# Optimization experiments

Hardware: AMD Instinct MI355X
Metric: run time of the kernel (lower is better)

The kernel has to match this reference:

```python
"""Two-layer hybrid decoder trunk with sandwich RMSNorm.

Layer 0 (even): one combined input projection feeds two parallel head groups,
  A = chunked gated DeltaNet (short causal conv on q/k/v, per-head decay, delta rule)
  B = S5-style complex-diagonal SSM (groups of 16 channels -> 64 complex states, ZOH,
      associative scan, Re(C x) + D u, GELU + half-GLU).
  Each group output is multiplied by its own SiLU gate path; outputs are concatenated
  and sent through one output projection.
Layer 1 (odd): short gated convolution mixer C, y = B * conv3(C * h), SiLU gate path,
  output projection.
Every sub-layer: x <- x + RMSNorm_post(mixer(RMSNorm_pre(x))).
Input x: (BATCH, SEQ, D_MODEL) float32. Output: (BATCH, SEQ, D_MODEL).
"""
import math
import jax
import jax.numpy as jnp
from jax import lax
import numpy as np

D_MODEL = 1024
BATCH = 2
SEQ = 8192
DEPTH = 2

N_EVEN = (DEPTH + 1) // 2
N_ODD = DEPTH // 2
RMS_EPS = 1e-6

GDN_HEADS = 8
GDN_DK = 128
GDN_DV = 128
GDN_CONV = 4
GDN_CHUNK = 64
GDN_QK = GDN_HEADS * GDN_DK
GDN_V = GDN_HEADS * GDN_DV

S5_WIDTH = D_MODEL
S5_GROUP = 16
S5_GROUPS = S5_WIDTH // S5_GROUP
S5_STATE = 64
S5_MIN_NEG = 1e-4

EVEN_SIZES = (2 * GDN_QK + GDN_V, GDN_V, GDN_HEADS, GDN_HEADS, S5_WIDTH, S5_WIDTH)
EVEN_PROJ = sum(EVEN_SIZES)
EVEN_MIX = GDN_V + S5_WIDTH

SC_WIDTH = 2 * D_MODEL
SC_CONV = 3


def rms_norm(x, w):
    xf = x.astype(jnp.float32)
    xf = xf * lax.rsqrt(jnp.mean(xf * xf, axis=-1, keepdims=True) + RMS_EPS)
    return (xf * w.astype(jnp.float32)).astype(x.dtype)


def l2_normalize(x):
    return x * lax.rsqrt(jnp.sum(x * x, axis=-1, keepdims=True) + RMS_EPS)


def causal_dwconv(x, w):
    k, c = w.shape
    return lax.conv_general_dilated(
        x, w[:, None, :], window_strides=(1,), padding=[(k - 1, 0)],
        dimension_numbers=("NWC", "WIO", "NWC"), feature_group_count=c)


def split_cols(t, sizes):
    idx = [int(i) for i in np.cumsum(sizes)[:-1]]
    return jnp.split(t, idx, axis=-1)


def gated_delta_rule_chunked(q, k, v, beta, g):
    """q,k: (B,S,H,Dk)  v: (B,S,H,Dv)  beta,g: (B,S,H) float32; g is log-decay (<=0).
    S_t = exp(g_t) S_{t-1} (I - beta_t k_t k_t^T) + beta_t k_t v_t^T,  o_t = S_t^T q_t."""
    bsz, s, h, dk = q.shape
    dv = v.shape[-1]
    c = GDN_CHUNK
    n = s // c

    def to_chunks(t):
        t = t.reshape((bsz, n, c, h) + t.shape[3:])
        return jnp.moveaxis(t, 3, 1)

    q, k, v, beta, g = (to_chunks(t) for t in (q, k, v, beta, g))
    gc = jnp.cumsum(g, axis=-1)
    causal = jnp.tril(jnp.ones((c, c), dtype=bool))
    strict = jnp.tril(jnp.ones((c, c), dtype=bool), -1)
    decay = jnp.exp(jnp.where(causal, gc[..., :, None] - gc[..., None, :], -jnp.inf))
    kb = k * beta[..., None]
    lower = jnp.where(strict, jnp.einsum("bhncd,bhnmd->bhncm", kb, k) * decay, 0.0)
    eye = jnp.eye(c, dtype=jnp.float32)
    rhs = jnp.concatenate([v * beta[..., None], kb * jnp.exp(gc)[..., None]], axis=-1)
    sol = lax.linalg.triangular_solve(lower + eye, rhs, left_side=True, lower=True,
                                      unit_diagonal=True)
    u_c, w_c = sol[..., :dv], sol[..., dv:]
    attn = jnp.einsum("bhncd,bhnmd->bhncm", q, k) * decay
    q_dec = q * jnp.exp(gc)[..., None]
    k_dec = k * jnp.exp(gc[..., -1:] - gc)[..., None]
    g_last = jnp.exp(gc[..., -1])

    def step(state, xs):
        q_n, a_n, u_n, w_n, k_n, gl_n = xs
        v_new = u_n - jnp.einsum("bhcd,bhde->bhce", w_n, state)
        o_n = (jnp.einsum("bhcd,bhde->bhce", q_n, state)
               + jnp.einsum("bhcm,bhme->bhce", a_n, v_new))
        state = state * gl_n[..., None, None] + jnp.einsum("bhcd,bhce->bhde", k_n, v_new)
        return state, o_n

    xs = tuple(jnp.moveaxis(t, 2, 0) for t in (q_dec, attn, u_c, w_c, k_dec, g_last))
    state0 = jnp.zeros((bsz, h, dk, dv), jnp.float32)
    _, o = lax.scan(step, state0, xs)
    return o.transpose(1, 0, 3, 2, 4).reshape(bsz, s, h, dv)


def _complex_affine_combine(e1, e2):
    a1r, a1i, b1r, b1i = e1
    a2r, a2i, b2r, b2i = e2
    return (a2r * a1r - a2i * a1i,
            a2r * a1i + a2i * a1r,
            a2r * b1r - a2i * b1i + b2r,
            a2r * b1i + a2i * b1r + b2i)


def s5_ssm(u, lam_re, lam_im, b_re, b_im, c_re, c_im, log_dt, d):
    """u: (B,S,W). Per group g: x_t = Abar x_{t-1} + Bbar u_t (complex, 64 states),
    y_t = Re(C x_t) + D u_t."""
    bsz, s, _ = u.shape
    f32 = jnp.float32
    uf = u.astype(f32).reshape(bsz, s, S5_GROUPS, S5_GROUP)
    lr = jnp.minimum(lam_re.astype(f32), -S5_MIN_NEG)
    li = lam_im.astype(f32)
    dt = jnp.exp(log_dt.astype(f32))[:, None]
    mag = jnp.exp(lr * dt)
    ab_re = mag * jnp.cos(li * dt)
    ab_im = mag * jnp.sin(li * dt)
    den = lr * lr + li * li
    nr, ni = ab_re - 1.0, ab_im
    f_re = (nr * lr + ni * li) / den
    f_im = (ni * lr - nr * li) / den
    br, bi = b_re.astype(f32), b_im.astype(f32)
    bb_re = f_re[..., None] * br - f_im[..., None] * bi
    bb_im = f_re[..., None] * bi + f_im[..., None] * br
    bu_re = jnp.einsum("bsgh,gph->bsgp", uf, bb_re)
    bu_im = jnp.einsum("bsgh,gph->bsgp", uf, bb_im)
    a_re = jnp.broadcast_to(ab_re, (1, s, S5_GROUPS, S5_STATE))
    a_im = jnp.broadcast_to(ab_im, (1, s, S5_GROUPS, S5_STATE))
    _, _, x_re, x_im = lax.associative_scan(
        _complex_affine_combine, (a_re, a_im, bu_re, bu_im), axis=1)
    y = (jnp.einsum("bsgp,ghp->bsgh", x_re, c_re.astype(f32))
         - jnp.einsum("bsgp,ghp->bsgh", x_im, c_im.astype(f32)))
    y = y.reshape(bsz, s, S5_WIDTH) + d.astype(f32) * u.astype(f32)
    return y.astype(u.dtype)


def even_mixer(h, w_in, conv_w, a_log, dt_bias, gdn_norm_w, lam_re, lam_im,
               b_re, b_im, c_re, c_im, log_dt, s5_d, w_glu, w_out):
    bsz, s, _ = h.shape
    f32 = jnp.float32
    proj = h @ w_in
    qkv, z_a, b_raw, a_raw, u, z_b = split_cols(proj, EVEN_SIZES)
    qkv = jax.nn.silu(causal_dwconv(qkv, conv_w))
    q, k, v = split_cols(qkv, (GDN_QK, GDN_QK, GDN_V))
    q = l2_normalize(q.astype(f32).reshape(bsz, s, GDN_HEADS, GDN_DK)) * (GDN_DK ** -0.5)
    k = l2_normalize(k.astype(f32).reshape(bsz, s, GDN_HEADS, GDN_DK))
    v = v.astype(f32).reshape(bsz, s, GDN_HEADS, GDN_DV)
    beta = jax.nn.sigmoid(b_raw.astype(f32))
    g = -jnp.exp(a_log.astype(f32)) * jax.nn.softplus(a_raw.astype(f32) + dt_bias.astype(f32))
    o = gated_delta_rule_chunked(q, k, v, beta, g)
    o = rms_norm(o, gdn_norm_w).reshape(bsz, s, GDN_V).astype(h.dtype)
    y_a = o * jax.nn.silu(z_a)
    y = jax.nn.gelu(s5_ssm(u, lam_re, lam_im, b_re, b_im, c_re, c_im, log_dt, s5_d))
    y = y * jax.nn.sigmoid(y @ w_glu)
    y_b = y * jax.nn.silu(z_b)
    return jnp.concatenate([y_a, y_b], axis=-1) @ w_out


def odd_mixer(h, w_in, conv_w, w_out):
    gb, gc, hv, z = split_cols(h @ w_in, (SC_WIDTH, SC_WIDTH, SC_WIDTH, SC_WIDTH))
    y = gb * causal_dwconv(gc * hv, conv_w)
    return (y * jax.nn.silu(z)) @ w_out


def setup_inputs(seed: int = 0) -> dict:
    key = jax.random.key(seed)
    ks = jax.random.split(key, 24)
    f32 = jnp.float32
    nrm = lambda k, shp, sc: jax.random.normal(k, shp, f32) * sc
    log_lo, log_hi = math.log(1e-3), math.log(1e-1)
    dt0 = jnp.exp(jax.random.uniform(ks[5], (N_EVEN, GDN_HEADS), f32, log_lo, log_hi))
    lam_im0 = jnp.pi * jnp.arange(S5_STATE, dtype=f32)
    return {
        "x": nrm(ks[0], (BATCH, SEQ, D_MODEL), 1.0),
        "norm_pre": 1.0 + nrm(ks[1], (DEPTH, D_MODEL), 0.02),
        "norm_post": 1.0 + nrm(ks[2], (DEPTH, D_MODEL), 0.02),
        "w_in_even": nrm(ks[3], (N_EVEN, D_MODEL, EVEN_PROJ), D_MODEL ** -0.5),
        "conv_qkv": nrm(ks[4], (N_EVEN, GDN_CONV, 2 * GDN_QK + GDN_V), GDN_CONV ** -0.5),
        "a_log": jnp.log(jax.random.uniform(ks[6], (N_EVEN, GDN_HEADS), f32, 1.0, 16.0)),
        "dt_bias": dt0 + jnp.log(-jnp.expm1(-dt0)),
        "gdn_norm_w": 1.0 + nrm(ks[7], (N_EVEN, GDN_DV), 0.02),
        "s5_lam_re": -0.5 + nrm(ks[8], (N_EVEN, S5_GROUPS, S5_STATE), 1e-3),
        "s5_lam_im": lam_im0 + nrm(ks[9], (N_EVEN, S5_GROUPS, S5_STATE), 1e-3),
        "s5_b_re": nrm(ks[10], (N_EVEN, S5_GROUPS, S5_STATE, S5_GROUP), (2 * S5_GROUP) ** -0.5),
        "s5_b_im": nrm(ks[11], (N_EVEN, S5_GROUPS, S5_STATE, S5_GROUP), (2 * S5_GROUP) ** -0.5),
        "s5_c_re": nrm(ks[12], (N_EVEN, S5_GROUPS, S5_GROUP, S5_STATE), S5_STATE ** -0.5),
        "s5_c_im": nrm(ks[13], (N_EVEN, S5_GROUPS, S5_GROUP, S5_STATE), S5_STATE ** -0.5),
        "s5_log_dt": jax.random.uniform(ks[14], (N_EVEN, S5_GROUPS), f32, log_lo, log_hi),
        "s5_d": nrm(ks[15], (N_EVEN, S5_WIDTH), 1.0),
        "w_glu": nrm(ks[16], (N_EVEN, S5_WIDTH, S5_WIDTH), S5_WIDTH ** -0.5),
        "w_out_even": nrm(ks[17], (N_EVEN, EVEN_MIX, D_MODEL), EVEN_MIX ** -0.5),
        "w_in_odd": nrm(ks[18], (N_ODD, D_MODEL, 4 * SC_WIDTH), D_MODEL ** -0.5),
        "conv_short": nrm(ks[19], (N_ODD, SC_CONV, SC_WIDTH), SC_CONV ** -0.5),
        "w_out_odd": nrm(ks[20], (N_ODD, SC_WIDTH, D_MODEL), SC_WIDTH ** -0.5),
    }


def reference(x, norm_pre, norm_post, w_in_even, conv_qkv, a_log, dt_bias, gdn_norm_w,
              s5_lam_re, s5_lam_im, s5_b_re, s5_b_im, s5_c_re, s5_c_im, s5_log_dt, s5_d,
              w_glu, w_out_even, w_in_odd, conv_short, w_out_odd):
    for layer in range(DEPTH):
        i = layer // 2
        h = rms_norm(x, norm_pre[layer])
        if layer % 2 == 0:
            y = even_mixer(h, w_in_even[i], conv_qkv[i], a_log[i], dt_bias[i], gdn_norm_w[i],
                           s5_lam_re[i], s5_lam_im[i], s5_b_re[i], s5_b_im[i],
                           s5_c_re[i], s5_c_im[i], s5_log_dt[i], s5_d[i],
                           w_glu[i], w_out_even[i])
        else:
            y = odd_mixer(h, w_in_odd[i], conv_short[i], w_out_odd[i])
        x = x + rms_norm(y, norm_post[layer]).astype(x.dtype)
    return x
```

## Files before the change

### kernel.hip

```cpp
#include <hip/hip_runtime.h>
#include <hip/hip_cooperative_groups.h>
#include <cstdio>
namespace cg = cooperative_groups;

#define LAS __attribute__((address_space(3)))
typedef unsigned short bf16_t;
typedef short bf16x8 __attribute__((ext_vector_type(8)));
typedef float f32x4 __attribute__((ext_vector_type(4)));
typedef float f32x16 __attribute__((ext_vector_type(16)));
typedef unsigned u32x4 __attribute__((ext_vector_type(4)));
typedef unsigned u32x2 __attribute__((ext_vector_type(2)));

constexpr int TOK = 16384, DM = 1024, SEQ = 8192;
constexpr int NP1 = 6400;
constexpr int NIT = 2048;

constexpr size_t OFF_WT1 = 0;
constexpr size_t OFF_WTG = OFF_WT1 + (size_t)NP1 * 1024 * 2;
constexpr size_t OFF_WTO0 = OFF_WTG + (size_t)1024 * 1024 * 2;
constexpr size_t OFF_WT2 = OFF_WTO0 + (size_t)1024 * 2048 * 2;
constexpr size_t OFF_WTO1 = OFF_WT2 + (size_t)8192 * 1024 * 2;
constexpr size_t OFF_H = OFF_WTO1 + (size_t)1024 * 2048 * 2;
constexpr size_t OFF_QKV = OFF_H + (size_t)TOK * 1024 * 2;
constexpr size_t OFF_UU = OFF_QKV + (size_t)TOK * 3072 * 2;
// ... 514 lines not shown
            for (int tp = 0; tp < 2; ++tp) { sXE[(chunk * 64 + n + 32 * tp) * 2 + 0] = st[tp][0]; sXE[(chunk * 64 + n + 32 * tp) * 2 + 1] = st[tp][1]; }
        }
    }
    __syncthreads();
    for (int rd = 0; rd < 2; ++rd) {
        const int chunk = wv + 8 * rd;
        float st[2][2] = {{0.f, 0.f}, {0.f, 0.f}};
        for (int c2 = 0; c2 < chunk; ++c2) {
#pragma unroll
            for (int tp = 0; tp < 2; ++tp) {
                const float er = sXE[(c2 * 64 + n + 32 * tp) * 2 + 0], ei = sXE[(c2 * 64 + n + 32 * tp) * 2 + 1];
                const float nr = C.a512r[tp] * st[tp][0] - C.a512i[tp] * st[tp][1] + er, ni = C.a512r[tp] * st[tp][1] + C.a512i[tp] * st[tp][0] + ei;
                st[tp][0] = nr; st[tp][1] = ni;
            }
        }
        s5_chunk<true>(C, UU, b, g, chunk, st, sX, lane);
    }
    __syncthreads();
}

__device__ __forceinline__ void phase_gdn_prep(const Prm& p, unsigned char* lds, int it0, int nrounds) {
    const int tid0 = threadIdx.x, hb = tid0 >> 8;
    unsigned char* base = lds + hb * 76800;
    bf16_t* sQ = (bf16_t*)base;
    bf16_t* sK = (bf16_t*)(base + 17408);
    bf16_t* sV = (bf16_t*)(base + 2 * 17408);
    float* sL = (float*)(base + 3 * 17408);
    float* sBeta = (float*)(base + 4 * 17408);
    float* sGc = sBeta + 64; float* sEg = sGc + 64; float* sBE = sEg + 64;
    float* sCW = sBE + 64;
    bf16_t* QKV = (bf16_t*)(p.ws + OFF_QKV); const bf16_t* HALO = (const bf16_t*)(p.ws + OFF_HALO);
    const float* BA = (const float*)(p.ws + OFF_BA); float* GL = (float*)(p.ws + OFF_GL);
    bf16_t* WB = (bf16_t*)(p.ws + OFF_WB); bf16_t* ATT = (bf16_t*)(p.ws + OFF_ATT);
    const float* convw = p.in[4];
    for (int rd = 0; rd < nrounds; ++rd) {
        int tid = tid0; asm volatile("" : "+v"(tid));
        const int ht = tid & 255, hw = (tid >> 6) & 3, lane = tid & 63, fr = lane & 15, fq = lane >> 4;
        const int it = it0 + rd * 2 + hb;
        const int b = it >> 10, h = (it >> 7) & 7, nc = it & 127;
        const size_t tokb = (size_t)b * SEQ + (size_t)nc * 64;
#pragma unroll
        for (int i = 0; i < 6; ++i) { const int idx = ht + 256 * i, s3 = idx >> 9, tap = (idx >> 7) & 3, ch = idx & 127; sCW[idx] = convw[tap * 3072 + s3 * 1024 + h * 128 + ch]; }
        __syncthreads();
        {
            const int t0 = (ht >> 4) * 4, cgp = ht & 15;
#pragma unroll 1
            for (int s = 0; s < 3; ++s) {
                const int col = s * 1024 + h * 128 + cgp * 8;
                u32x4 xr[7];
#pragma unroll
                for (int i = 0; i < 7; ++i) {
                    const int tt = t0 - 3 + i;
                    xr[i] = (u32x4){0u, 0u, 0u, 0u};
                    if (tt >= 0) xr[i] = *(const u32x4*)(QKV + (tokb + tt) * 3072 + col);
                    else if (nc > 0) xr[i] = *(const u32x4*)(HALO + ((size_t)(b * 128 + nc - 1) * 3 + (3 + tt)) * 3072 + col);
                }
                f32x4 w0[4], w1[4];
#pragma unroll
                for (int j = 0; j < 4; ++j) { w0[j] = *(const f32x4*)(sCW + s * 512 + j * 128 + cgp * 8); w1[j] = *(const f32x4*)(sCW + s * 512 + j * 128 + cgp * 8 + 4); }
                float o[4][8], ss[4];
#pragma unroll
                for (int tk = 0; tk < 4; ++tk) {
                    float a[8];
#pragma unroll
                    for (int e = 0; e < 8; ++e) a[e] = 0.f;
#pragma unroll
                    for (int j = 0; j < 4; ++j) {
                        const u32x4 xv = xr[tk + j];
                        a[0] += w0[j][0] * lo2f(xv.x); a[1] += w0[j][1] * hi2f(xv.x); a[2] += w0[j][2] * lo2f(xv.y); a[3] += w0[j][3] * hi2f(xv.y);
                        a[4] += w1[j][0] * lo2f(xv.z); a[5] += w1[j][1] * hi2f(xv.z); a[6] += w1[j][2] * lo2f(xv.w); a[7] += w1[j][3] * hi2f(xv.w);
                    }
                    float acc2 = 0.f;
#pragma unroll
                    for (int e = 0; e < 8; ++e) { const float v = siluf_(a[e]); o[tk][e] = v; acc2 += v * v; }
                    ss[tk] = acc2;
                }
                bf16_t* dst = (s == 0 ? sQ : (s == 1 ? sK : sV)) + t0 * 136 + cgp * 8;
#pragma unroll
                for (int tk = 0; tk < 4; ++tk) {
                    float sc = 1.0f;
                    if (s < 2) { float q = ss[tk]; q += __shfl_xor(q, 1); q += __shfl_xor(q, 2); q += __shfl_xor(q, 4); q += __shfl_xor(q, 8); sc = rsqrtf(q + 1e-6f) * (s == 0 ? 0.08838834764831845f : 1.0f); }
                    u32x4 pk;
                    pk.x = pk2(o[tk][0] * sc, o[tk][1] * sc); pk.y = pk2(o[tk][2] * sc, o[tk][3] * sc); pk.z = pk2(o[tk][4] * sc, o[tk][5] * sc); pk.w = pk2(o[tk][6] * sc, o[tk][7] * sc);
                    *(u32x4*)(dst + tk * 136) = pk;
                }
            }
        }
        if (hw == 0) {
            const size_t tg = tokb + lane;
            const float braw = BA[tg * 16 + h], araw = BA[tg * 16 + 8 + h];
            const float beta = 1.0f / (1.0f + expf(-braw));
            const float xx = araw + p.in[6][h];
            const float sp = xx > 20.f ? xx : log1pf(expf(xx));
            float gg = -expf(p.in[5][h]) * sp;
#pragma unroll
            for (int off = 1; off < 64; off <<= 1) { const float o = __shfl_up(gg, off); if (lane >= off) gg += o; }
            sBeta[lane] = beta; sGc[lane] = gg; sEg[lane] = expf(gg); sBE[lane] = beta * expf(gg);
            if (lane == 63) GL[it] = expf(gg);
        }
        __syncthreads();
        {
            bf16x8 aK[4], aQ[4];
#pragma unroll
            for (int ks = 0; ks < 4; ++ks) { aK[ks] = *(const bf16x8*)(sK + (16 * hw + fr) * 136 + 32 * ks + 8 * fq); aQ[ks] = *(const bf16x8*)(sQ + (16 * hw + fr) * 136 + 32 * ks + 8 * fq); }
#pragma unroll
            for (int nt = 0; nt < 4; ++nt) {
                f32x4 kk = (f32x4){0.f, 0.f, 0.f, 0.f}, qk = (f32x4){0.f, 0.f, 0.f, 0.f};
#pragma unroll
                for (int ks = 0; ks < 4; ++ks) {
                    const bf16x8 bK = *(const bf16x8*)(sK + (16 * nt + fr) * 136 + 32 * ks + 8 * fq);
                    kk = __builtin_amdgcn_mfma_f32_16x16x32_bf16(aK[ks], bK, kk, 0, 0, 0);
                    qk = __builtin_amdgcn_mfma_f32_16x16x32_bf16(aQ[ks], bK, qk, 0, 0, 0);
                }
                const int mcol = 16 * nt + fr; const float gm = sGc[mcol];
#pragma unroll
                for (int j = 0; j < 4; ++j) {
                    const int c = 16 * hw + 4 * fq + j;
                    const float dec = __expf(fminf(sGc[c] - gm, 0.f));
                    sL[c * 68 + mcol] = (mcol < c) ? kk[j] * sBeta[c] * dec : 0.f;
                    ATT[(size_t)it * 4096 + c * 64 + mcol] = f2bf((mcol <= c) ? qk[j] * dec : 0.f);
                }
            }
        }
        __syncthreads();
        {
            float x[64];
            const bool isU = ht < 128; const int jc = ht & 127;
            const bf16_t* src = isU ? sV : sK;
            const float* fac = isU ? sBeta : sBE;
#pragma unroll
            for (int cb = 0; cb < 16; ++cb) {
                float a[4];
#pragma unroll
                for (int r = 0; r < 4; ++r) a[r] = bf2f(src[(4 * cb + r) * 136 + jc]) * fac[4 * cb + r];
#pragma unroll
                for (int m4 = 0; m4 < cb; ++m4)
#pragma unroll
                    for (int r = 0; r < 4; ++r) {
                        const f32x4 l = *(const f32x4*)(sL + (4 * cb + r) * 68 + 4 * m4);
                        a[r] -= l[0] * x[4 * m4] + l[1] * x[4 * m4 + 1] + l[2] * x[4 * m4 + 2] + l[3] * x[4 * m4 + 3];
                    }
                const f32x4 d1 = *(const f32x4*)(sL + (4 * cb + 1) * 68 + 4 * cb), d2 = *(const f32x4*)(sL + (4 * cb + 2) * 68 + 4 * cb), d3 = *(const f32x4*)(sL + (4 * cb + 3) * 68 + 4 * cb);
                x[4 * cb] = a[0];
                x[4 * cb + 1] = a[1] - d1[0] * x[4 * cb];
                x[4 * cb + 2] = a[2] - d2[0] * x[4 * cb] - d2[1] * x[4 * cb + 1];
                x[4 * cb + 3] = a[3] - d3[0] * x[4 * cb] - d3[1] * x[4 * cb + 1] - d3[2] * x[4 * cb + 2];
            }
            if (isU) {
                const int w8 = jc >> 4, nn = jc & 15;
#pragma unroll
                for (int rq = 0; rq < 4; ++rq)
#pragma unroll
                    for (int pc = 0; pc < 2; ++pc) {
                        const int c0 = 32 * pc + 4 * rq;
                        u32x4 o; o.x = pk2(x[c0 + 0], x[c0 + 1]); o.y = pk2(x[c0 + 2], x[c0 + 3]); o.z = pk2(x[c0 + 16], x[c0 + 17]); o.w = pk2(x[c0 + 18], x[c0 + 19]);
                        const int L = ((w8 * 2 + pc) * 64 + rq * 16 + nn) * 8;
                        *(u32x4*)(QKV + (tokb + (L >> 7)) * 3072 + 2048 + h * 128 + (L & 127)) = o;
                    }
            }
            __syncthreads();
            if (!isU) {
                bf16_t* sW2 = (bf16_t*)sL;
#pragma unroll
                for (int c = 0; c < 64; ++c) sW2[c * 136 + jc] = f2bf(-x[c]);
            }
        }
        __syncthreads();
        {
            const bf16_t* sW2 = (const bf16_t*)sL;
#pragma unroll
            for (int i = 0; i < 4; ++i) { const int ch = ht + 256 * i, r = ch >> 4, c8 = (ch & 15) * 8; *(u32x4*)(WB + (size_t)it * 8192 + r * 128 + c8) = *(const u32x4*)(sW2 + r * 136 + c8); }
        }
        {
            const int c = ht >> 2, ds = (ht & 3) * 32; const float eg = sEg[c];
#pragma unroll
            for (int c8 = 0; c8 < 4; ++c8) {
                const u32x4 v = *(const u32x4*)(sQ + c * 136 + ds + c8 * 8); u32x4 o;
                o.x = pk2(lo2f(v.x) * eg, hi2f(v.x) * eg); o.y = pk2(lo2f(v.y) * eg, hi2f(v.y) * eg); o.z = pk2(lo2f(v.z) * eg, hi2f(v.z) * eg); o.w = pk2(lo2f(v.w) * eg, hi2f(v.w) * eg);
                *(u32x4*)(QKV + (tokb + c) * 3072 + h * 128 + ds + c8 * 8) = o;
            }
            const int d = ht >> 1, cs = (ht & 1) * 32; const float gl = sGc[63];
#pragma unroll
            for (int c8 = 0; c8 < 4; ++c8) {
                float v[8];
#pragma unroll
                for (int e = 0; e < 8; ++e) { const int cc = cs + c8 * 8 + e; v[e] = bf2f(sK[cc * 136 + d]) * __expf(gl - sGc[cc]); }
                u32x4 o; o.x = pk2(v[0], v[1]); o.y = pk2(v[2], v[3]); o.z = pk2(v[4], v[5]); o.w = pk2(v[6], v[7]);
                *(u32x4*)(QKV + (tokb + (d >> 1)) * 3072 + 1024 + h * 128 + (d & 1) * 64 + cs + c8 * 8) = o;
            }
        }
        __syncthreads();
    }
}

constexpr int SC_RW = 288, SC_RK = 160;
constexpr int SC_QD = 64 * SC_RW, SC_KT = 2 * 64 * SC_RW, SC_AT = SC_KT + 128 * SC_RK, SC_U = SC_AT + 64 * SC_RK, SC_STAGE = SC_U + 8192;
static_assert(2 * SC_STAGE <= LDS_BYTES && SC_U % 16 == 0 && SC_STAGE % 16 == 0, "scan LDS layout");
struct ScanRegs { u32x4 rw[4], rq[4], rk[4], ru[2], ra[2]; };
__device__ __forceinline__ void scan_load(ScanRegs& R, const bf16_t* QKV, const bf16_t* WB, const bf16_t* ATT, int b, int h, int jh, int it, int nc, int lt) {
    const size_t tokb = (size_t)b * SEQ + (size_t)nc * 64;
#pragma unroll
    for (int i = 0; i < 4; ++i) { const int ch = lt + 256 * i, r = ch >> 4, c8 = (ch & 15) * 8;
        R.rw[i] = *(const u32x4*)(WB + (size_t)it * 8192 + r * 128 + c8);
        const bf16_t* qp = QKV + (tokb + r) * 3072 + h * 128 + c8;
        R.rq[i] = *(const u32x4*)(qp); R.rk[i] = *(const u32x4*)(qp + 1024); }
#pragma unroll
    for (int i = 0; i < 2; ++i) { const int ch = lt + 256 * i; R.ra[i] = *(const u32x4*)(ATT + (size_t)it * 4096 + ch * 8);
        const int L = jh * 4096 + ch * 8; R.ru[i] = *(const u32x4*)(QKV + (tokb + (L >> 7)) * 3072 + 2048 + h * 128 + (L & 127)); }
}
__device__ __forceinline__ void st32p(unsigned char* rowp, int g, u32x4 v) {
    const int pt = g & 3; unsigned char* p = rowp + 64 * (g >> 2) + 32 * (pt & 1) + 8 * (pt >> 1);
    *(u32x2*)p = (u32x2){v.x, v.y}; *(u32x2*)(p + 16) = (u32x2){v.z, v.w};
}
__device__ __forceinline__ void scan_store(const ScanRegs& R, unsigned char* sbp, int lt) {
#pragma unroll
    for (int i = 0; i < 4; ++i) { const int ch = lt + 256 * i, r = ch >> 4, g = ch & 15;
        st32p(sbp + r * SC_RW, g, R.rw[i]);
        st32p(sbp + SC_QD + r * SC_RW, g, R.rq[i]);
        const int d = 2 * r + (g >> 3), gk = g & 7;
        st32p(sbp + SC_KT + d * SC_RK, gk, R.rk[i]); }
#pragma unroll
    for (int i = 0; i < 2; ++i) { const int ch = lt + 256 * i, r = ch >> 3, g = ch & 7; st32p(sbp + SC_AT + r * SC_RK, g, R.ra[i]); *(u32x4*)(sbp + SC_U + ch * 16) = R.ru[i]; }
}
__device__ __forceinline__ bf16x8 pack2(const f32x4& a, const f32x4& b) {
    u32x4 r; r.x = pk2(a[0], a[1]); r.y = pk2(a[2], a[3]); r.z = pk2(b[0], b[1]); r.w = pk2(b[2], b[3]); return __builtin_bit_cast(bf16x8, r);
}
#define SCAN_BAR() do { asm volatile("s_waitcnt lgkmcnt(0)" ::: "memory"); __builtin_amdgcn_s_barrier(); asm volatile("" ::: "memory"); } while (0)
#define MF16(a, b, c) __builtin_amdgcn_mfma_f32_16x16x32_bf16(a, b, c, 0, 0, 0)
__device__ __forceinline__ void phase_gdn_scan(const Prm& p, unsigned char* lds, int blk) {
    const int tid = threadIdx.x, wv = tid >> 6, lane = tid & 63, n = lane & 15, kq = lane >> 4;
    const int bh = blk & 15, jh = blk >> 4, b = bh >> 3, h = bh & 7;
    const bf16_t* QKV = (const bf16_t*)(p.ws + OFF_QKV); const bf16_t* WB = (const bf16_t*)(p.ws + OFF_WB); const bf16_t* ATT = (const bf16_t*)(p.ws + OFF_ATT);
    const float* GL = (const float*)(p.ws + OFF_GL); bf16_t* O = (bf16_t*)(p.ws + OFF_H);
    const int itb = bh * 128;
    if (wv >= 4) {
        const int lt = tid - 256;
        ScanRegs RA, RB;
        scan_load(RA, QKV, WB, ATT, b, h, jh, itb, 0, lt);
        scan_store(RA, lds, lt);
        __builtin_amdgcn_sched_barrier(0);
        scan_load(RA, QKV, WB, ATT, b, h, jh, itb + 1, 1, lt);
        __builtin_amdgcn_sched_barrier(0);
        scan_load(RB, QKV, WB, ATT, b, h, jh, itb + 2, 2, lt);
        __builtin_amdgcn_sched_barrier(0);
        SCAN_BAR();
        for (int nc = 0; nc < 128; nc += 2) {
            __builtin_amdgcn_sched_barrier(0);
            scan_store(RA, lds + SC_STAGE, lt);
            __builtin_amdgcn_sched_barrier(0);
            { const int c3 = nc + 3 < 128 ? nc + 3 : 127; scan_load(RA, QKV, WB, ATT, b, h, jh, itb + c3, c3, lt); }
            __builtin_amdgcn_sched_barrier(0);
            SCAN_BAR();
            __builtin_amdgcn_sched_barrier(0);
            scan_store(RB, lds, lt);
            __builtin_amdgcn_sched_barrier(0);
            { const int c4 = nc + 4 < 128 ? nc + 4 : 127; scan_load(RB, QKV, WB, ATT, b, h, jh, itb + c4, c4, lt); }
            SCAN_BAR();
        }
    } else {
        const float gl0 = GL[itb + lane], gl1 = GL[itb + 64 + lane];
        f32x4 S[8];
#pragma unroll
        for (int dt = 0; dt < 8; ++dt) S[dt] = (f32x4){0.f, 0.f, 0.f, 0.f};
        const int e = 64 * jh + 16 * wv + n;
        SCAN_BAR();
        for (int nc = 0; nc < 128; ++nc) {
            const unsigned char* sbp = lds + (nc & 1) * SC_STAGE;
            const float gl = __builtin_bit_cast(float, __builtin_amdgcn_readlane(__builtin_bit_cast(int, nc < 64 ? gl0 : gl1), nc & 63));
            const unsigned char* pw = sbp + n * SC_RW + 16 * kq;
            const unsigned char* pk = sbp + SC_KT + n * SC_RK + 16 * kq;
            f32x4 V[4], Oa[4];
#pragma unroll
            for (int pc = 0; pc < 2; ++pc) {
                const u32x4 uu = *(const u32x4*)(sbp + SC_U + ((wv * 2 + pc) * 64 + lane) * 16);
                V[2 * pc] = (f32x4){lo2f(uu.x), hi2f(uu.x), lo2f(uu.y), hi2f(uu.y)}; V[2 * pc + 1] = (f32x4){lo2f(uu.z), hi2f(uu.z), lo2f(uu.w), hi2f(uu.w)};
            }
#pragma unroll
            for (int ct = 0; ct < 4; ++ct) Oa[ct] = (f32x4){0.f, 0.f, 0.f, 0.f};
            bf16x8 fa[2][8];
#define LD_WQ(dst, ks_) do { _Pragma("unroll") for (int mt = 0; mt < 4; ++mt) { dst[mt] = *(const bf16x8*)(pw + mt * 16 * SC_RW + 64 * (ks_)); dst[4 + mt] = *(const bf16x8*)(pw + SC_QD + mt * 16 * SC_RW + 64 * (ks_)); } } while (0)
            LD_WQ(fa[0], 0);
#pragma unroll
            for (int ks = 0; ks < 4; ++ks) {
                if (ks < 3) LD_WQ(fa[(ks + 1) & 1], ks + 1);
                const bf16x8 sb8 = pack2(S[2 * ks], S[2 * ks + 1]);
                __builtin_amdgcn_sched_barrier(0);
#pragma unroll
                for (int mt = 0; mt < 4; ++mt) { V[mt] = MF16(fa[ks & 1][mt], sb8, V[mt]); Oa[mt] = MF16(fa[ks & 1][4 + mt], sb8, Oa[mt]); }
                __builtin_amdgcn_sched_barrier(0);
            }
#undef LD_WQ
            bf16x8 fb[2][12];
#define LD_AK(dst, k2_) do { _Pragma("unroll") for (int mt = 0; mt < 4; ++mt) dst[mt] = *(const bf16x8*)(pk + (SC_AT - SC_KT) + mt * 16 * SC_RK + 64 * (k2_)); \
                             _Pragma("unroll") for (int dt = 0; dt < 8; ++dt) dst[4 + dt] = *(const bf16x8*)(pk + dt * 16 * SC_RK + 64 * (k2_)); } while (0)
            LD_AK(fb[0], 0);
            bf16x8 Vb[2];
            Vb[0] = pack2(V[0], V[1]); Vb[1] = pack2(V[2], V[3]);
#pragma unroll
            for (int dt = 0; dt < 8; ++dt) S[dt] *= gl;
#pragma unroll
            for (int k2 = 0; k2 < 2; ++k2) {
                if (k2 < 1) LD_AK(fb[1], 1);
                __builtin_amdgcn_sched_barrier(0);
#pragma unroll
                for (int mt = 0; mt < 4; ++mt) Oa[mt] = MF16(fb[k2][mt], Vb[k2], Oa[mt]);
#pragma unroll
                for (int dt = 0; dt < 8; ++dt) S[dt] = MF16(fb[k2][4 + dt], Vb[k2], S[dt]);
                __builtin_amdgcn_sched_barrier(0);
            }
#undef LD_AK
            bf16_t* obase = O + (size_t)(itb + nc) * 8192 + e * 64 + 4 * kq;
#pragma unroll
            for (int ct = 0; ct < 4; ++ct) { u32x2 o2; o2.x = pk2(Oa[ct][0], Oa[ct][1]); o2.y = pk2(Oa[ct][2], Oa[ct][3]); *(u32x2*)(obase + 16 * ct) = o2; }
            SCAN_BAR();
        }
    }
    __syncthreads();
}

__device__ __forceinline__ void phase_ya(const Prm& p, unsigned char* lds) {
    const bf16_t* OT = (const bf16_t*)(p.ws + OFF_H); bf16_t* SZA = (bf16_t*)p.out;
    const float* gw = p.in[7];
    bf16_t* sT = (bf16_t*)lds;
    float* sPart = (float*)(lds + 16384);
    const int tid = threadIdx.x, w = tid >> 6, c = tid & 63;
    for (int it = blockIdx.x; it < NIT; it += gridDim.x) {
        const int b = it >> 10, h = (it >> 7) & 7, nc = it & 127;
        const size_t tok = (size_t)b * SEQ + (size_t)nc * 64 + c;
#pragma unroll
        for (int i = 0; i < 2; ++i) { const int ch = tid + 512 * i; *(u32x4*)(sT + ch * 8) = *(const u32x4*)(OT + (size_t)it * 8192 + ch * 8); }
        const u32x4 z0 = *(const u32x4*)(SZA + tok * 1024 + h * 128 + 16 * w), z1 = *(const u32x4*)(SZA + tok * 1024 + h * 128 + 16 * w + 8);
        __syncthreads();
        float o[16]; float ss = 0.f;
#pragma unroll
        for (int j = 0; j < 16; ++j) { o[j] = bf2f(sT[(16 * w + j) * 64 + c]); ss += o[j] * o[j]; }
        sPart[w * 64 + c] = ss;
        __syncthreads();
        float tot = 0.f;
#pragma unroll
        for (int k = 0; k < 8; ++k) tot += sPart[k * 64 + c];
        const float rstd = rsqrtf(tot * (1.0f / 128.0f) + 1e-6f);
        const unsigned zz[8] = {z0.x, z0.y, z0.z, z0.w, z1.x, z1.y, z1.z, z1.w};
        unsigned r[8];
#pragma unroll
        for (int j = 0; j < 8; ++j)
            r[j] = pk2(o[2 * j] * rstd * gw[16 * w + 2 * j] * lo2f(zz[j]), o[2 * j + 1] * rstd * gw[16 * w + 2 * j + 1] * hi2f(zz[j]));
        *(u32x4*)(SZA + tok * 1024 + h * 128 + 16 * w) = (u32x4){r[0], r[1], r[2], r[3]};
        *(u32x4*)(SZA + tok * 1024 + h * 128 + 16 * w + 8) = (u32x4){r[4], r[5], r[6], r[7]};
        __syncthreads();
    }
}
__device__ __forceinline__ void phase_conv3(const Prm& p) {
    const bf16_t* P = (const bf16_t*)(p.ws + OFF_P); bf16_t* Q = (bf16_t*)(p.ws + OFF_Q); const float* cw = p.in[19];
    const int nth = gridDim.x * 512;
    for (int idx = blockIdx.x * 512 + threadIdx.x; idx < TOK * 256; idx += nth) {
        const int t = idx >> 8, c8 = (idx & 255) * 8, ts = t & (SEQ - 1);
        const u32x4 z4 = (u32x4){0u, 0u, 0u, 0u};
        const u32x4 p0 = *(const u32x4*)(P + (size_t)t * 2048 + c8);
        const u32x4 p1 = ts >= 1 ? *(const u32x4*)(P + (size_t)(t - 1) * 2048 + c8) : z4;
        const u32x4 p2 = ts >= 2 ? *(const u32x4*)(P + (size_t)(t - 2) * 2048 + c8) : z4;
        const u32x4 q = *(const u32x4*)(Q + (size_t)t * 2048 + c8);
        float r[8];
        const unsigned pa[4] = {p0.x, p0.y, p0.z, p0.w}, pb[4] = {p1.x, p1.y, p1.z, p1.w}, pc[4] = {p2.x, p2.y, p2.z, p2.w}, qa[4] = {q.x, q.y, q.z, q.w};
#pragma unroll
        for (int e = 0; e < 4; ++e) {
            const int c = c8 + 2 * e;
            r[2 * e] = lo2f(qa[e]) * (cw[c] * lo2f(pc[e]) + cw[2048 + c] * lo2f(pb[e]) + cw[4096 + c] * lo2f(pa[e]));
            r[2 * e + 1] = hi2f(qa[e]) * (cw[c + 1] * hi2f(pc[e]) + cw[2048 + c + 1] * hi2f(pb[e]) + cw[4096 + c + 1] * hi2f(pa[e]));
        }
        u32x4 o; o.x = pk2(r[0], r[1]); o.y = pk2(r[2], r[3]); o.z = pk2(r[4], r[5]); o.w = pk2(r[6], r[7]);
        *(u32x4*)(Q + (size_t)t * 2048 + c8) = o;
    }
}

#define XB_TMO      128
#define XB_XCNT(j)  (256  + 64 * (j))
#define XB_XSUB(j)  (1280 + 64 * (j))
#define XB_XGEN(j)  (2304 + 64 * (j))
#define XB_TOP      3328
#define XB_TOPGEN   3392
#define XCD_BAR_WORDS 3456
#define XB_SPIN_CAP (1u << 18)

__device__ __forceinline__ unsigned xb_ld(unsigned* p)              { return __hip_atomic_load(p, __ATOMIC_RELAXED, __HIP_MEMORY_SCOPE_AGENT); }
__device__ __forceinline__ unsigned xb_add(unsigned* p, unsigned v) { return __hip_atomic_fetch_add(p, v, __ATOMIC_RELAXED, __HIP_MEMORY_SCOPE_AGENT); }
__device__ __forceinline__ unsigned xb_xcc_id() { return (unsigned)__builtin_amdgcn_s_getreg((3 << 11) | 20) & 0xFu; }
#define XB_SPIN(cond, bar) do { unsigned _sp = 0; while (cond) { __builtin_amdgcn_s_sleep(1); \
    if ((++_sp & 255u) == 0u) { if (xb_ld(&(bar)[XB_TMO])) break; if (_sp > XB_SPIN_CAP) { atomicAdd(&(bar)[XB_TMO], 1u); break; } } } } while (0)

struct XcdBarrier {
    unsigned* bar; unsigned x;
    volatile LAS unsigned* st;
};

__device__ __forceinline__ XcdBarrier xcd_barrier_post(unsigned* bar, volatile LAS unsigned* st) {
    XcdBarrier b; b.bar = bar; b.x = xb_xcc_id(); b.st = st;
    if (threadIdx.x == 0) (void)xb_add(&bar[XB_XCNT(b.x)], 1u);
    return b;
}
__device__ __forceinline__ void xcd_barrier_complete(unsigned* bar, unsigned x, unsigned& nloc, unsigned& nx) {
    const unsigned G = gridDim.x * gridDim.y * gridDim.z;
    unsigned sum, cnt, mine, sp = 0u;
    for (;;) {
        sum = 0u; cnt = 0u; mine = 0u;
#pragma unroll
        for (unsigned j = 0; j < 16; ++j) { const unsigned c = xb_ld(&bar[XB_XCNT(j)]); sum += c; cnt += (c > 0u) ? 1u : 0u; mine = (j == x) ? c : mine; }
        if (sum == G) break;
        __builtin_amdgcn_s_sleep(1);
        if ((++sp & 255u) == 0u) { if (xb_ld(&bar[XB_TMO])) break; if (sp > XB_SPIN_CAP) { atomicAdd(&bar[XB_TMO], 1u); break; } }
    }
    nloc = mine > 0u ? mine : 1u; nx = cnt > 0u ? cnt : 1u;
}

__device__ __forceinline__ void xcd_barrier(const XcdBarrier& b) {
    asm volatile("s_waitcnt vmcnt(0)" ::: "memory");
    __syncthreads();
    if (threadIdx.x == 0) {
        unsigned* bar = b.bar;
        __builtin_amdgcn_s_waitcnt(0);
        unsigned nloc = b.st[0], nx = b.st[1];
        if (nloc == 0u) { xcd_barrier_complete(bar, b.x, nloc, nx); b.st[0] = nloc; b.st[1] = nx; }
        const unsigned old = xb_add(&bar[XB_XSUB(b.x)], 1u);
        const unsigned gen = old / nloc;
        if (old + 1u == (gen + 1u) * nloc) {
            __builtin_amdgcn_fence(__ATOMIC_RELEASE, "agent");
            asm volatile("s_waitcnt vmcnt(0)" ::: "memory");
            const unsigned og = xb_add(&bar[XB_TOP], 1u);
            const unsigned tg = og / nx;
            if (og + 1u == (tg + 1u) * nx) xb_add(&bar[XB_TOPGEN], 1u);
            else XB_SPIN(xb_ld(&bar[XB_TOPGEN]) == tg, bar);
            __builtin_amdgcn_fence(__ATOMIC_ACQUIRE, "agent");
            xb_add(&bar[XB_XGEN(b.x)], 1u);
            asm volatile("s_waitcnt vmcnt(0)" ::: "memory");
        } else {
            XB_SPIN(xb_ld(&bar[XB_XGEN(b.x)]) == gen, bar);
            __builtin_amdgcn_fence(__ATOMIC_ACQUIRE, "agent");
            asm volatile("s_waitcnt vmcnt(0)" ::: "memory");
        }
    }
    __syncthreads();
}

constexpr int NPHASE = 11;
#define REP_GEMM 1
#define REP_SYNC 1
#define REP_SCAN 1
#define SCAN_PROBE 1
#define REP_P0 1
#ifndef PHM
#define PHM 0x7FF
#endif
__global__ void __launch_bounds__(512, 2) mega(Prm p) {
    extern __shared__ __attribute__((aligned(16))) unsigned char shm[];
    LAS unsigned char* lds3 = (LAS unsigned char*)shm;
    unsigned char* ws = p.ws;
    volatile LAS unsigned* xst = (volatile LAS unsigned*)(lds3 + LDS_BYTES);
    if (threadIdx.x == 0) { xst[0] = 0u; xst[1] = 0u; }
    __syncthreads();
    XcdBarrier xb{};
    const bool multi = (p.ph_hi - p.ph_lo) > 1;
    if (multi) xb = xcd_barrier_post((unsigned*)(ws + OFF_BAR), xst);
    if (p.ph_lo < 0) cg::this_grid().sync();
#define PH_BEGIN(i) if (((PHM >> (i)) & 1) && p.ph_lo <= (i) && (i) < p.ph_hi) { if ((i) > p.ph_lo) { xcd_barrier(xb); if (REP_SYNC > 1) xcd_barrier(xb); } pg8::StaticOrder S; (void)S;
#define PH_END }
    PH_BEGIN(0)
        for (int rep = 0; rep < REP_P0; ++rep) {
        phase_convert(p, shm, 0, 1856, gridDim.x, blockIdx.x);
        phase_rmsnorm_x(p.in[0], p.in[1], (bf16_t*)(ws + OFF_H)); __syncthreads(); }
    PH_END
    PH_BEGIN(1)
        pg8::Gemm g{(const bf16_t*)(ws + OFF_H), (const bf16_t*)(ws + OFF_WT1), TOK, NP1, 1024, (const bf16_t*)(ws + OFF_H), 1024, 64};
        Epi1 E{(bf16_t*)(ws + OFF_QKV), (bf16_t*)p.out, (bf16_t*)(ws + OFF_UU), (bf16_t*)p.out + (size_t)TOK * 1024, (float*)(ws + OFF_BA), (bf16_t*)(ws + OFF_HALO)};
        S.init(TOK, NP1, gridDim.x, blockIdx.x); for (int rep = 0; rep < REP_GEMM; ++rep) { pg8::gemm_phase(lds3, g, S, E); __syncthreads(); }
    PH_END
    PH_BEGIN(2)
        {
            unsigned* ctr = (unsigned*)(ws + OFF_BAR) + 3600;
            volatile LAS unsigned* sIt = xst + 2;
            for (;;) {
                if (threadIdx.x == 0) sIt[0] = __hip_atomic_fetch_add(ctr, 2u, __ATOMIC_RELAXED, __HIP_MEMORY_SCOPE_AGENT);
                __syncthreads();
                const unsigned it0 = sIt[0];
                __syncthreads();
                if (it0 >= (unsigned)NIT) break;
                phase_gdn_prep(p, shm, (int)it0, 1);
            }
        }
    PH_END
    PH_BEGIN(3)
        if (blockIdx.x < 32) phase_gdn_scan(p, shm, blockIdx.x);
        else {
            const int ob = blockIdx.x - 32, nob = gridDim.x - 32;
            if (ob < 128) phase_s5(p, shm, ob);
            {
                unsigned* cnt = (unsigned*)(ws + OFF_BAR) + 3700;
                asm volatile("s_waitcnt vmcnt(0)" ::: "memory");
                __syncthreads();
                if (threadIdx.x == 0) {
                    __builtin_amdgcn_fence(__ATOMIC_RELEASE, "agent");
                    asm volatile("s_waitcnt vmcnt(0)" ::: "memory");
                    __hip_atomic_fetch_add(cnt, 1u, __ATOMIC_RELAXED, __HIP_MEMORY_SCOPE_AGENT);
                    unsigned sp = 0;
                    while (__hip_atomic_load(cnt, __ATOMIC_RELAXED, __HIP_MEMORY_SCOPE_AGENT) < (unsigned)nob) { __builtin_amdgcn_s_sleep(2); if (++sp > (1u << 22)) break; }
                    __builtin_amdgcn_fence(__ATOMIC_ACQUIRE, "agent");
                    asm volatile("s_waitcnt vmcnt(0)" ::: "memory");
                }
                __syncthreads();
            }
            pg8::Gemm g{(const bf16_t*)(ws + OFF_UU), (const bf16_t*)(ws + OFF_WTG), TOK, 1024, 1024, (const bf16_t*)(ws + OFF_UU), 1024, 64};
            EpiGlu E{(const bf16_t*)(ws + OFF_UU), (bf16_t*)p.out + (size_t)TOK * 1024};
            S.init(TOK, 1024, nob, ob); pg8::gemm_phase(lds3, g, S, E);
            __syncthreads();
            if (ob >= 32) phase_convert(p, shm, 1856, 4928, nob - 32, ob - 32);
        }
    PH_END
    PH_BEGIN(4)
        phase_ya(p, shm);
    PH_END
    PH_BEGIN(5)
        pg8::Gemm g{(const bf16_t*)p.out, (const bf16_t*)(ws + OFF_WTO0), TOK, 1024, 2048, (const bf16_t*)p.out + (size_t)TOK * 1024, 1024, 16};
        EpiB16 E{(bf16_t*)(ws + OFF_QKV)};
        S.init(TOK, 1024, gridDim.x, blockIdx.x); for (int rep = 0; rep < REP_GEMM; ++rep) { pg8::gemm_phase(lds3, g, S, E); __syncthreads(); }
    PH_END
    PH_BEGIN(6)
        phase_post<true>(p.in[0], (const bf16_t*)(ws + OFF_QKV), p.in[2], p.out, p.in[1] + 1024, (bf16_t*)(ws + OFF_H));
    PH_END
    PH_BEGIN(7)
        pg8::Gemm g{(const bf16_t*)(ws + OFF_H), (const bf16_t*)(ws + OFF_WT2), TOK, 8192, 1024, (const bf16_t*)(ws + OFF_H), 1024, 64};
        Epi2 E{(bf16_t*)(ws + OFF_P), (bf16_t*)(ws + OFF_Q)};
        S.init(TOK, 8192, gridDim.x, blockIdx.x); for (int rep = 0; rep < REP_GEMM; ++rep) { pg8::gemm_phase(lds3, g, S, E); __syncthreads(); }
    PH_END
    PH_BEGIN(8)
        phase_conv3(p);
    PH_END
    PH_BEGIN(9)
        pg8::Gemm g{(const bf16_t*)(ws + OFF_Q), (const bf16_t*)(ws + OFF_WTO1), TOK, 1024, 2048, (const bf16_t*)(ws + OFF_Q), 2048, 64};
        EpiB16 E{(bf16_t*)(ws + OFF_P)};
        S.init(TOK, 1024, gridDim.x, blockIdx.x); for (int rep = 0; rep < REP_GEMM; ++rep) { pg8::gemm_phase(lds3, g, S, E); __syncthreads(); }
    PH_END
    PH_BEGIN(10)
        phase_post<false>(p.out, (const bf16_t*)(ws + OFF_P), p.in[2] + 1024, p.out, nullptr, nullptr);
    PH_END
}

#ifndef N_LAUNCH_MODE
#define N_LAUNCH_MODE 1
#endif

extern "C" void kernel_launch(void* const* d_in, const int* in_sizes, int n_in, void* d_out, int out_size, void* d_ws, size_t ws_size, hipStream_t stream) {
    static int ready = 0;
    if (!ready) {
        if (n_in != 21 || ws_size < WS_END || out_size != TOK * DM) { fprintf(stderr, "kernel_launch: unexpected shapes (n_in %d ws %zu out %d)\n", n_in, ws_size, out_size); ready = -1; return; }
        if (hipFuncSetAttribute((const void*)mega, hipFuncAttributeMaxDynamicSharedMemorySize, LDS_BYTES + 16) != hipSuccess) { fprintf(stderr, "kernel_launch: hipFuncSetAttribute failed\n"); ready = -1; return; }
        ready = 1;
    }
    if (ready < 0) return;
    Prm p{};
    for (int i = 0; i < 21; ++i) p.in[i] = (const float*)d_in[i];
    p.out = (float*)d_out; p.ws = (unsigned char*)d_ws;
#if N_LAUNCH_MODE == 1
    p.ph_lo = 0; p.ph_hi = NPHASE;
    void* args[] = {&p};
    if (hipMemsetAsync((unsigned char*)d_ws + OFF_BAR, 0, 16384, stream) != hipSuccess) { fprintf(stderr, "memset failed\n"); return; }
    hipError_t e = hipLaunchCooperativeKernel((const void*)mega, dim3(256), dim3(512), args, LDS_BYTES + 16, stream);
    if (e != hipSuccess) fprintf(stderr, "cooperative launch failed: %s\n", hipGetErrorString(e));
#else
    for (int ph = 0; ph < NPHASE; ++ph) {
        p.ph_lo = ph; p.ph_hi = ph + 1;
        hipLaunchKernelGGL(mega, dim3(256), dim3(512), LDS_BYTES + 16, stream, p);
    }
#endif
}
```

Before: 1.212 ms.

## Stream GDN scan operands into LDS via direct global-to-LDS DMA with swizzled layout

The producer waves of the chunked delta-rule scan no longer stage data through registers with explicit LDS stores. They issue global_load_lds DMA into a triple-buffered W/Q region and a double-buffered K/A region, using XOR-swizzled offsets instead of padded row pitches. The consumer waves now prefetch the U operand straight from global memory into registers two chunks ahead, and the U packing in the prep phase and the output store widths are changed to match. The aim is to cut producer register and VALU traffic, reduce LDS bank conflicts, and deepen the prefetch along the serial scan critical path. The cost is fragile vmcnt accounting and swizzle indexing that must agree between producer and consumer.

```diff
diff --git a/kernel.hip b/kernel.hip
--- a/kernel.hip
+++ b/kernel.hip
@@ -690,8 +690,8 @@
                 for (int rq = 0; rq < 4; ++rq)
 #pragma unroll
                     for (int pc = 0; pc < 2; ++pc) {
-                        const int c0 = 32 * pc + 4 * rq;
-                        u32x4 o; o.x = pk2(x[c0 + 0], x[c0 + 1]); o.y = pk2(x[c0 + 2], x[c0 + 3]); o.z = pk2(x[c0 + 16], x[c0 + 17]); o.w = pk2(x[c0 + 18], x[c0 + 19]);
+                        const int c0 = 32 * pc + 8 * rq;
+                        u32x4 o; o.x = pk2(x[c0 + 0], x[c0 + 1]); o.y = pk2(x[c0 + 2], x[c0 + 3]); o.z = pk2(x[c0 + 4], x[c0 + 5]); o.w = pk2(x[c0 + 6], x[c0 + 7]);
                         const int L = ((w8 * 2 + pc) * 64 + rq * 16 + nn) * 8;
                         *(u32x4*)(QKV + (tokb + (L >> 7)) * 3072 + 2048 + h * 128 + (L & 127)) = o;
                     }
@@ -731,92 +731,90 @@
     }
 }
 
-constexpr int SC_RW = 288, SC_RK = 160;
-constexpr int SC_QD = 64 * SC_RW, SC_KT = 2 * 64 * SC_RW, SC_AT = SC_KT + 128 * SC_RK, SC_U = SC_AT + 64 * SC_RK, SC_STAGE = SC_U + 8192;
-static_assert(2 * SC_STAGE <= LDS_BYTES && SC_U % 16 == 0 && SC_STAGE % 16 == 0, "scan LDS layout");
-struct ScanRegs { u32x4 rw[4], rq[4], rk[4], ru[2], ra[2]; };
-__device__ __forceinline__ void scan_load(ScanRegs& R, const bf16_t* QKV, const bf16_t* WB, const bf16_t* ATT, int b, int h, int jh, int it, int nc, int lt) {
-    const size_t tokb = (size_t)b * SEQ + (size_t)nc * 64;
-#pragma unroll
-    for (int i = 0; i < 4; ++i) { const int ch = lt + 256 * i, r = ch >> 4, c8 = (ch & 15) * 8;
-        R.rw[i] = *(const u32x4*)(WB + (size_t)it * 8192 + r * 128 + c8);
-        const bf16_t* qp = QKV + (tokb + r) * 3072 + h * 128 + c8;
-        R.rq[i] = *(const u32x4*)(qp); R.rk[i] = *(const u32x4*)(qp + 1024); }
-#pragma unroll
-    for (int i = 0; i < 2; ++i) { const int ch = lt + 256 * i; R.ra[i] = *(const u32x4*)(ATT + (size_t)it * 4096 + ch * 8);
-        const int L = jh * 4096 + ch * 8; R.ru[i] = *(const u32x4*)(QKV + (tokb + (L >> 7)) * 3072 + 2048 + h * 128 + (L & 127)); }
-}
-__device__ __forceinline__ void st32p(unsigned char* rowp, int g, u32x4 v) {
-    const int pt = g & 3; unsigned char* p = rowp + 64 * (g >> 2) + 32 * (pt & 1) + 8 * (pt >> 1);
-    *(u32x2*)p = (u32x2){v.x, v.y}; *(u32x2*)(p + 16) = (u32x2){v.z, v.w};
-}
-__device__ __forceinline__ void scan_store(const ScanRegs& R, unsigned char* sbp, int lt) {
-#pragma unroll
-    for (int i = 0; i < 4; ++i) { const int ch = lt + 256 * i, r = ch >> 4, g = ch & 15;
-        st32p(sbp + r * SC_RW, g, R.rw[i]);
-        st32p(sbp + SC_QD + r * SC_RW, g, R.rq[i]);
-        const int d = 2 * r + (g >> 3), gk = g & 7;
-        st32p(sbp + SC_KT + d * SC_RK, gk, R.rk[i]); }
-#pragma unroll
-    for (int i = 0; i < 2; ++i) { const int ch = lt + 256 * i, r = ch >> 3, g = ch & 7; st32p(sbp + SC_AT + r * SC_RK, g, R.ra[i]); *(u32x4*)(sbp + SC_U + ch * 16) = R.ru[i]; }
-}
+constexpr int SC_WQ = 32768, SC_KA = 24576, SC_KA0 = 3 * SC_WQ;
+static_assert(SC_KA0 + 2 * SC_KA <= LDS_BYTES, "scan LDS layout");
 __device__ __forceinline__ bf16x8 pack2(const f32x4& a, const f32x4& b) {
     u32x4 r; r.x = pk2(a[0], a[1]); r.y = pk2(a[2], a[3]); r.z = pk2(b[0], b[1]); r.w = pk2(b[2], b[3]); return __builtin_bit_cast(bf16x8, r);
 }
-#define SCAN_BAR() do { asm volatile("s_waitcnt lgkmcnt(0)" ::: "memory"); __builtin_amdgcn_s_barrier(); asm volatile("" ::: "memory"); } while (0)
 #define MF16(a, b, c) __builtin_amdgcn_mfma_f32_16x16x32_bf16(a, b, c, 0, 0, 0)
-__device__ __forceinline__ void phase_gdn_scan(const Prm& p, unsigned char* lds, int blk) {
-    const int tid = threadIdx.x, wv = tid >> 6, lane = tid & 63, n = lane & 15, kq = lane >> 4;
+#define DMA16(src, dst) __builtin_amdgcn_global_load_lds((const unsigned*)(src), (LAS unsigned*)(dst), 16, 0, 0)
+__device__ __forceinline__ void phase_gdn_scan(const Prm& p, LAS unsigned char* lds, int blk) {
+    const int tid = threadIdx.x, wv = __builtin_amdgcn_readfirstlane(tid >> 6), lane = tid & 63, n = lane & 15, kq = lane >> 4;
     const int bh = blk & 15, jh = blk >> 4, b = bh >> 3, h = bh & 7;
     const bf16_t* QKV = (const bf16_t*)(p.ws + OFF_QKV); const bf16_t* WB = (const bf16_t*)(p.ws + OFF_WB); const bf16_t* ATT = (const bf16_t*)(p.ws + OFF_ATT);
     const float* GL = (const float*)(p.ws + OFF_GL); bf16_t* O = (bf16_t*)(p.ws + OFF_H);
     const int itb = bh * 128;
+    const bf16_t* qkv_b = QKV + (size_t)b * SEQ * 3072;
     if (wv >= 4) {
-        const int lt = tid - 256;
-        ScanRegs RA, RB;
-        scan_load(RA, QKV, WB, ATT, b, h, jh, itb, 0, lt);
-        scan_store(RA, lds, lt);
-        __builtin_amdgcn_sched_barrier(0);
-        scan_load(RA, QKV, WB, ATT, b, h, jh, itb + 1, 1, lt);
-        __builtin_amdgcn_sched_barrier(0);
-        scan_load(RB, QKV, WB, ATT, b, h, jh, itb + 2, 2, lt);
-        __builtin_amdgcn_sched_barrier(0);
-        SCAN_BAR();
-        for (int nc = 0; nc < 128; nc += 2) {
-            __builtin_amdgcn_sched_barrier(0);
-            scan_store(RA, lds + SC_STAGE, lt);
-            __builtin_amdgcn_sched_barrier(0);
-            { const int c3 = nc + 3 < 128 ? nc + 3 : 127; scan_load(RA, QKV, WB, ATT, b, h, jh, itb + c3, c3, lt); }
-            __builtin_amdgcn_sched_barrier(0);
-            SCAN_BAR();
-            __builtin_amdgcn_sched_barrier(0);
-            scan_store(RB, lds, lt);
-            __builtin_amdgcn_sched_barrier(0);
-            { const int c4 = nc + 4 < 128 ? nc + 4 : 127; scan_load(RB, QKV, WB, ATT, b, h, jh, itb + c4, c4, lt); }
-            SCAN_BAR();
-        }
+        const int lw = wv - 4;
+        __builtin_amdgcn_s_setprio(3);
+        unsigned oW[4], oQ[4], oK[4], oA[2];
+#pragma unroll
+        for (int i = 0; i < 4; ++i) {
+            { const int q = lw * 4 + i, row = 4 * q + (lane >> 4), pg = lane & 15, g = pg ^ ((row & 3) | (((row >> 3) & 3) << 2)); oW[i] = (unsigned)(row * 128 + g * 8); oQ[i] = (unsigned)(row * 3072 + h * 128 + g * 8); }
+            { const int q = lw * 4 + i, d = 8 * q + (lane >> 3), pg = lane & 7, g = pg ^ ((d & 3) | (((d >> 3) & 1) << 2)); oK[i] = (unsigned)((d >> 1) * 3072 + 1024 + h * 128 + (d & 1) * 64 + g * 8); }
+        }
+#pragma unroll
+        for (int i = 0; i < 2; ++i) { const int q = lw * 2 + i, c = 8 * q + (lane >> 3), pg = lane & 7, g = pg ^ ((c & 3) | (((c >> 3) & 1) << 2)); oA[i] = (unsigned)(c * 64 + g * 8); }
+#define ISSUE_WQ(ck, st) do { const bf16_t* wb_ = WB + (size_t)(itb + (ck)) * 8192; const bf16_t* qb_ = qkv_b + (size_t)(ck) * 64 * 3072; LAS unsigned char* d_ = lds + (st) * SC_WQ + lw * 4096; \
+        _Pragma("unroll") for (int i = 0; i < 4; ++i) { DMA16(wb_ + oW[i], d_ + i * 1024); DMA16(qb_ + oQ[i], d_ + 16384 + i * 1024); } } while (0)
+#define ISSUE_KA(ck, st) do { const bf16_t* qb_ = qkv_b + (size_t)(ck) * 64 * 3072; const bf16_t* ab_ = ATT + (size_t)(itb + (ck)) * 4096; LAS unsigned char* d_ = lds + SC_KA0 + (st) * SC_KA; \
+        _Pragma("unroll") for (int i = 0; i < 4; ++i) DMA16(qb_ + oK[i], d_ + (lw * 4 + i) * 1024); \
+        _Pragma("unroll") for (int i = 0; i < 2; ++i) DMA16(ab_ + oA[i], d_ + 16384 + (lw * 2 + i) * 1024); } while (0)
+        ISSUE_WQ(0, 0); ISSUE_KA(0, 0); ISSUE_WQ(1, 1);
+        asm volatile("s_waitcnt vmcnt(0)" ::: "memory"); __builtin_amdgcn_s_barrier(); asm volatile("" ::: "memory");
+        int s3 = 2;
+        for (int nc = 0; nc < 128; ++nc) {
+            const int c1 = nc + 1 < 128 ? nc + 1 : 127, c2 = nc + 2 < 128 ? nc + 2 : 127;
+            ISSUE_KA(c1, (nc + 1) & 1);
+            ISSUE_WQ(c2, s3);
+            s3 = s3 == 2 ? 0 : s3 + 1;
+            asm volatile("s_waitcnt vmcnt(8)" ::: "memory");
+            __builtin_amdgcn_s_barrier(); asm volatile("" ::: "memory");
+        }
+        asm volatile("s_waitcnt vmcnt(0)" ::: "memory");
+        __builtin_amdgcn_s_setprio(0);
+#undef ISSUE_WQ
+#undef ISSUE_KA
     } else {
         const float gl0 = GL[itb + lane], gl1 = GL[itb + 64 + lane];
         f32x4 S[8];
 #pragma unroll
         for (int dt = 0; dt < 8; ++dt) S[dt] = (f32x4){0.f, 0.f, 0.f, 0.f};
         const int e = 64 * jh + 16 * wv + n;
-        SCAN_BAR();
+        unsigned uo[2];
+#pragma unroll
+        for (int pc = 0; pc < 2; ++pc) { const int L = (((4 * jh + wv) * 2 + pc) * 64 + lane) * 8; uo[pc] = (unsigned)((L >> 7) * 3072 + 2048 + h * 128 + (L & 127)); }
+        u32x4 ua[2], ub[2];
+#pragma unroll
+        for (int pc = 0; pc < 2; ++pc) { ua[pc] = *(const u32x4*)(qkv_b + uo[pc]); ub[pc] = *(const u32x4*)(qkv_b + (size_t)64 * 3072 + uo[pc]); }
+        const int rowb = 8 * (n >> 2) + (n & 3), swk = (n & 3) | (((n >> 2) & 1) << 2);
+        unsigned offW[4], offK[2];
+#pragma unroll
+        for (int ks = 0; ks < 4; ++ks) offW[ks] = (unsigned)(rowb * 256 + (((4 * ks + kq) ^ n) << 4));
+#pragma unroll
+        for (int k2 = 0; k2 < 2; ++k2) offK[k2] = (unsigned)(rowb * 128 + (((4 * k2 + kq) ^ swk) << 4));
+        asm volatile("s_waitcnt lgkmcnt(0)" ::: "memory"); __builtin_amdgcn_s_barrier(); asm volatile("" ::: "memory");
+        int s3 = 0;
         for (int nc = 0; nc < 128; ++nc) {
-            const unsigned char* sbp = lds + (nc & 1) * SC_STAGE;
+            const LAS unsigned char* sWQ = lds + s3 * SC_WQ; const LAS unsigned char* sKA = lds + SC_KA0 + (nc & 1) * SC_KA;
+            s3 = s3 == 2 ? 0 : s3 + 1;
             const float gl = __builtin_bit_cast(float, __builtin_amdgcn_readlane(__builtin_bit_cast(int, nc < 64 ? gl0 : gl1), nc & 63));
-            const unsigned char* pw = sbp + n * SC_RW + 16 * kq;
-            const unsigned char* pk = sbp + SC_KT + n * SC_RK + 16 * kq;
             f32x4 V[4], Oa[4];
 #pragma unroll
             for (int pc = 0; pc < 2; ++pc) {
-                const u32x4 uu = *(const u32x4*)(sbp + SC_U + ((wv * 2 + pc) * 64 + lane) * 16);
+                const u32x4 uu = ua[pc];
                 V[2 * pc] = (f32x4){lo2f(uu.x), hi2f(uu.x), lo2f(uu.y), hi2f(uu.y)}; V[2 * pc + 1] = (f32x4){lo2f(uu.z), hi2f(uu.z), lo2f(uu.w), hi2f(uu.w)};
-            }
+                ua[pc] = ub[pc];
+            }
+            { const int c2 = nc + 2 < 128 ? nc + 2 : 127; const bf16_t* ubase = qkv_b + (size_t)c2 * 64 * 3072;
+#pragma unroll
+              for (int pc = 0; pc < 2; ++pc) ub[pc] = *(const u32x4*)(ubase + uo[pc]); }
 #pragma unroll
             for (int ct = 0; ct < 4; ++ct) Oa[ct] = (f32x4){0.f, 0.f, 0.f, 0.f};
             bf16x8 fa[2][8];
-#define LD_WQ(dst, ks_) do { _Pragma("unroll") for (int mt = 0; mt < 4; ++mt) { dst[mt] = *(const bf16x8*)(pw + mt * 16 * SC_RW + 64 * (ks_)); dst[4 + mt] = *(const bf16x8*)(pw + SC_QD + mt * 16 * SC_RW + 64 * (ks_)); } } while (0)
+#define TOFF(t, pitch) ((32 * ((t) >> 1) + 4 * ((t) & 1)) * (pitch))
+#define LD_WQ(dst, ks_) do { _Pragma("unroll") for (int mt = 0; mt < 4; ++mt) { dst[mt] = *(const LAS bf16x8*)(sWQ + offW[ks_] + TOFF(mt, 256)); dst[4 + mt] = *(const LAS bf16x8*)(sWQ + 16384 + offW[ks_] + TOFF(mt, 256)); } } while (0)
             LD_WQ(fa[0], 0);
 #pragma unroll
             for (int ks = 0; ks < 4; ++ks) {
@@ -829,8 +827,8 @@
             }
 #undef LD_WQ
             bf16x8 fb[2][12];
-#define LD_AK(dst, k2_) do { _Pragma("unroll") for (int mt = 0; mt < 4; ++mt) dst[mt] = *(const bf16x8*)(pk + (SC_AT - SC_KT) + mt * 16 * SC_RK + 64 * (k2_)); \
-                             _Pragma("unroll") for (int dt = 0; dt < 8; ++dt) dst[4 + dt] = *(const bf16x8*)(pk + dt * 16 * SC_RK + 64 * (k2_)); } while (0)
+#define LD_AK(dst, k2_) do { _Pragma("unroll") for (int mt = 0; mt < 4; ++mt) dst[mt] = *(const LAS bf16x8*)(sKA + 16384 + offK[k2_] + TOFF(mt, 128)); \
+                             _Pragma("unroll") for (int dt = 0; dt < 8; ++dt) dst[4 + dt] = *(const LAS bf16x8*)(sKA + offK[k2_] + TOFF(dt, 128)); } while (0)
             LD_AK(fb[0], 0);
             bf16x8 Vb[2];
             Vb[0] = pack2(V[0], V[1]); Vb[1] = pack2(V[2], V[3]);
@@ -847,10 +845,11 @@
                 __builtin_amdgcn_sched_barrier(0);
             }
 #undef LD_AK
-            bf16_t* obase = O + (size_t)(itb + nc) * 8192 + e * 64 + 4 * kq;
-#pragma unroll
-            for (int ct = 0; ct < 4; ++ct) { u32x2 o2; o2.x = pk2(Oa[ct][0], Oa[ct][1]); o2.y = pk2(Oa[ct][2], Oa[ct][3]); *(u32x2*)(obase + 16 * ct) = o2; }
-            SCAN_BAR();
+#undef TOFF
+            bf16_t* obase = O + (size_t)(itb + nc) * 8192 + e * 64 + 8 * kq;
+#pragma unroll
+            for (int pc = 0; pc < 2; ++pc) *(u32x4*)(obase + 32 * pc) = pack8(Oa[2 * pc], Oa[2 * pc + 1]);
+            asm volatile("s_waitcnt lgkmcnt(0)" ::: "memory"); __builtin_amdgcn_s_barrier(); asm volatile("" ::: "memory");
         }
     }
     __syncthreads();
@@ -1026,7 +1025,7 @@
         }
     PH_END
     PH_BEGIN(3)
-        if (blockIdx.x < 32) phase_gdn_scan(p, shm, blockIdx.x);
+        if (blockIdx.x < 32) phase_gdn_scan(p, lds3, blockIdx.x);
         else {
             const int ob = blockIdx.x - 32, nob = gridDim.x - 32;
             if (ob < 128) phase_s5(p, shm, ob);
```

Result: no change. 1.188 ms (-2.0%).
